# Kernel optimization log

Measured on AMD Instinct MI355X. Metric: run time of the kernel, lower is better.

Reference implementation:

```python
import math
import jax, jax.numpy as jnp
from jax import lax

D_MODEL = 1024
BATCH = 4
SEQ = 8192
DEPTH = 4
DEC_BATCH = 8
DEC_SEQ = 4096

N_MIXERS = 3
ROPE_THETA = 500000.0
NORM_EPS = 1e-6

A_HEADS = 8
A_HEAD_DIM = D_MODEL // (2 * A_HEADS)
A_V_DIM = 2 * A_HEAD_DIM
A_QK_WIDTH = 2 * A_HEADS * A_HEAD_DIM
A_V_WIDTH = A_HEADS * A_V_DIM
A_Q_BLOCK = 128
A_LAYERS = (DEPTH + 2) // N_MIXERS

B_HEADS = 16
B_HEAD_DIM = D_MODEL // B_HEADS
B_PATTERNS = ((128, 1), (512, 4), (2048, 16))
B_GROUPS = len(B_PATTERNS)
B_LAYERS = (DEPTH + 1) // N_MIXERS

C_EXPAND = 128
C_HEADS = D_MODEL // C_EXPAND
C_KEY_DIM = C_EXPAND
C_VAL_DIM = D_MODEL // C_HEADS
C_WIDTH = C_HEADS * C_KEY_DIM
C_VWIDTH = C_HEADS * C_VAL_DIM
C_CHUNK = 64
C_LAYERS = DEPTH // N_MIXERS

D_FF = 2816
CONV_WIDTH = 3


def rms_norm(x, g, eps=NORM_EPS):
    xf = x.astype(jnp.float32)
    y = xf * lax.rsqrt(jnp.mean(xf * xf, axis=-1, keepdims=True) + eps)
    return (y * g.astype(jnp.float32)).astype(x.dtype)


def rope_partial(x, pos):
    hd = x.shape[-1]
    rot = hd // 4
    half = rot // 2
    inv_freq = ROPE_THETA ** (-jnp.arange(half, dtype=jnp.float32) / half)
    ang = pos[:, None] * inv_freq[None, :]
    cos = jnp.cos(ang)[:, None, :]
    sin = jnp.sin(ang)[:, None, :]
    xf = x.astype(jnp.float32)
    x1, x2, rest = xf[..., :half], xf[..., half:rot], xf[..., rot:]
    out = jnp.concatenate([x1 * cos - x2 * sin, x2 * cos + x1 * sin, rest], axis=-1)
    return out.astype(x.dtype)


def diff_lambda_init(layer):
    return 0.8 - 0.6 * math.exp(-0.3 * layer)


def diff_attention(h, w_qkv, lam_vecs, subln_g, w_o, pos, lam_init):
    B, S, _ = h.shape
    q, k, v = jnp.split(h @ w_qkv, [A_QK_WIDTH, 2 * A_QK_WIDTH], axis=-1)
    q = rope_partial(q.reshape(B, S, 2 * A_HEADS, A_HEAD_DIM), pos)
    k = rope_partial(k.reshape(B, S, 2 * A_HEADS, A_HEAD_DIM), pos)
    q = q.reshape(B, S, A_HEADS, 2, A_HEAD_DIM).transpose(0, 2, 3, 1, 4) * (A_HEAD_DIM ** -0.5)
    k = k.reshape(B, S, A_HEADS, 2, A_HEAD_DIM).transpose(0, 2, 3, 1, 4)
    v = v.reshape(B, S, A_HEADS, A_V_DIM).transpose(0, 2, 1, 3)
    lf = lam_vecs.astype(jnp.float32)
    lam = jnp.exp(jnp.sum(lf[0] * lf[1])) - jnp.exp(jnp.sum(lf[2] * lf[3])) + lam_init
    n_blk = S // A_Q_BLOCK
    q_blocks = jnp.moveaxis(q.reshape(B, A_HEADS, 2, n_blk, A_Q_BLOCK, A_HEAD_DIM), 3, 0)

    def attend(qb):
        s = jnp.einsum('bhiqd,bhikd->bhiqk', qb, k).astype(jnp.float32)
        p = jax.nn.softmax(s, axis=-1)
        a = p[:, :, 0] - lam * p[:, :, 1]
        return jnp.einsum('bhqk,bhkv->bhqv', a.astype(v.dtype), v)

    o = lax.map(attend, q_blocks)
    o = jnp.moveaxis(o, 0, 2).reshape(B, A_HEADS, S, A_V_DIM)
    o = rms_norm(o, subln_g, 1e-5) * (1.0 - lam_init)
    o = o.transpose(0, 2, 1, 3).reshape(B, S, A_V_WIDTH)
    return o @ w_o


def dilated_band_attention(q, k, v, dilation, half_w):
    B, S, H, hd = q.shape
    L = S // dilation
    nb = -(-L // half_w)
    Lp = nb * half_w

    def to_residue(t):
        t = t.reshape(B, L, dilation, H, t.shape[-1]).transpose(0, 2, 3, 1, 4)
        return jnp.pad(t, ((0, 0), (0, 0), (0, 0), (0, Lp - L), (0, 0)))

    qb = to_residue(q).reshape(B, dilation, H, nb, half_w, hd)

    def band(t):
        tp = jnp.pad(t, ((0, 0), (0, 0), (0, 0), (half_w, half_w), (0, 0)))
        tp = tp.reshape(B, dilation, H, nb + 2, half_w, hd)
        return jnp.concatenate([tp[:, :, :, :-2], tp[:, :, :, 1:-1], tp[:, :, :, 2:]], axis=4)

    kb = band(to_residue(k))
    vb = band(to_residue(v))
    s = jnp.einsum('brhnqe,brhnke->brhnqk', qb, kb).astype(jnp.float32) * (hd ** -0.5)
    qi = jnp.arange(nb)[:, None] * half_w + jnp.arange(half_w)[None, :]
    ki = jnp.arange(nb)[:, None] * half_w - half_w + jnp.arange(3 * half_w)[None, :]
    valid = ((jnp.abs(qi[:, :, None] - ki[:, None, :]) <= half_w)
             & (ki[:, None, :] >= 0) & (ki[:, None, :] < L))
    s = jnp.where(valid, s, -jnp.inf)
    lse = jax.nn.logsumexp(s, axis=-1)
    p = jnp.exp(s - lse[..., None])
    o = jnp.einsum('brhnqk,brhnke->brhnqe', p.astype(v.dtype), vb)

    def from_residue(t):
        c = t.shape[-1]
        t = t.reshape(B, dilation, H, Lp, c)[:, :, :, :L]
        return t.transpose(0, 3, 1, 2, 4).reshape(B, S, H, c)

    return from_residue(o), from_residue(lse[..., None])[..., 0]


def dilated_mixture_attention(h, w_qkv, w_o, pos):
    B, S, _ = h.shape
    qkv = (h @ w_qkv).reshape(B, S, B_GROUPS, 3, B_HEADS, B_HEAD_DIM)
    outs, lses = [], []
    for g, (window, dilation) in enumerate(B_PATTERNS):
        q = rope_partial(qkv[:, :, g, 0], pos)
        k = rope_partial(qkv[:, :, g, 1], pos)
        o, lse = dilated_band_attention(q, k, qkv[:, :, g, 2], dilation, window // (2 * dilation))
        outs.append(o)
        lses.append(lse)
    wts = jax.nn.softmax(jnp.stack(lses, axis=0), axis=0)
    o = jnp.einsum('gbsh,gbshe->bshe', wts, jnp.stack(outs, axis=0).astype(jnp.float32))
    return o.reshape(B, S, B_HEADS * B_HEAD_DIM).astype(h.dtype) @ w_o


def hgrn_lower_bounds(lb_logits):
    p = jax.nn.softmax(lb_logits.astype(jnp.float32), axis=0)
    return jnp.cumsum(p, axis=0) - p[0]


def gla_chunk_scan(q, k, v, log_f):
    B, T, H, K = q.shape
    V = v.shape[-1]
    n = T // C_CHUNK

    def split(t):
        return t.reshape(B, n, C_CHUNK, H, t.shape[-1]).transpose(1, 0, 3, 2, 4)

    causal = jnp.tril(jnp.ones((C_CHUNK, C_CHUNK), dtype=bool))[:, :, None]

    def step(state, blk):
        qb, kb, vb, gb = blk
        G = jnp.cumsum(gb, axis=2)
        o_inter = jnp.einsum('bhtk,bhkv->bhtv', qb * jnp.exp(G), state)
        decay = jnp.exp(jnp.where(causal, G[:, :, :, None, :] - G[:, :, None, :, :], -jnp.inf))
        scores = jnp.einsum('bhtk,bhsk,bhtsk->bhts', qb, kb, decay)
        o_intra = jnp.einsum('bhts,bhsv->bhtv', scores, vb)
        G_end = G[:, :, -1]
        state = (jnp.exp(G_end)[..., None] * state
                 + jnp.einsum('bhsk,bhsv->bhkv', kb * jnp.exp(G_end[:, :, None] - G), vb))
        return state, o_inter + o_intra

    state0 = jnp.zeros((B, H, K, V), jnp.float32)
    _, o = lax.scan(step, state0, (split(q), split(k), split(v), split(log_f)))
    return o.transpose(1, 0, 3, 2, 4).reshape(B, T, H, V)


def hgrn2_bidirectional(h, w_in, lb, gnorm_g, w_o):
    B, S, _ = h.shape
    q, f_fw, f_bw, i, g = jnp.split(
        (h @ w_in).astype(jnp.float32),
        [C_WIDTH, 2 * C_WIDTH, 3 * C_WIDTH, 3 * C_WIDTH + C_VWIDTH], axis=-1)

    def heads(t, d):
        return t.reshape(B, S, C_HEADS, d)

    q = heads(jax.nn.silu(q), C_KEY_DIM) * (C_KEY_DIM ** -0.5)
    v = heads(i, C_VAL_DIM)
    log_lb = jnp.log(lb)
    log_1m_lb = jnp.log1p(-lb)

    def scan_dir(fz, reverse):
        log_f = heads(jnp.logaddexp(log_lb, log_1m_lb + jax.nn.log_sigmoid(fz)), C_KEY_DIM)
        k = -jnp.expm1(log_f)
        flip = (lambda t: t[:, ::-1]) if reverse else (lambda t: t)
        return flip(gla_chunk_scan(flip(q), flip(k), flip(v), flip(log_f)))

    o = scan_dir(f_fw, False) + scan_dir(f_bw, True)
    o = rms_norm(o, gnorm_g) * jax.nn.silu(heads(g, C_VAL_DIM))
    return o.reshape(B, S, C_VWIDTH).astype(h.dtype) @ w_o


def conv_glu_ffn(x, w_in, conv_w, conv_b, w_out):
    S = x.shape[1]
    u = x @ w_in
    pad = CONV_WIDTH // 2
    up = jnp.pad(u, ((0, 0), (pad, pad), (0, 0)))
    acc = conv_b
    for t in range(CONV_WIDTH):
        acc = acc + up[:, t:t + S] * conv_w[t]
    a, b = jnp.split(acc, 2, axis=-1)
    return (jax.nn.gelu(a, approximate=True) * b) @ w_out


def trunk(x, norm_g, a_w_qkv, a_lambda, a_subln_g, a_w_o, b_w_qkv, b_w_o,
          c_w_in, c_lb_logits, c_gnorm_g, c_w_o, f_w_in, f_conv_w, f_conv_b, f_w_out):
    S = x.shape[1]
    pos = jnp.arange(S, dtype=jnp.float32)
    lbs = hgrn_lower_bounds(c_lb_logits)
    for layer in range(DEPTH):
        kind = layer % N_MIXERS
        j = layer // N_MIXERS
        h = rms_norm(x, norm_g[layer, 0])
        if kind == 0:
            h = diff_attention(h, a_w_qkv[j], a_lambda[j], a_subln_g[j], a_w_o[j], pos,
                               diff_lambda_init(layer))
        elif kind == 1:
            h = dilated_mixture_attention(h, b_w_qkv[j], b_w_o[j], pos)
        else:
            h = hgrn2_bidirectional(h, c_w_in[j], lbs[layer], c_gnorm_g[j], c_w_o[j])
        x = x + rms_norm(h, norm_g[layer, 1])
        h = rms_norm(x, norm_g[layer, 2])
        h = conv_glu_ffn(h, f_w_in[layer], f_conv_w[layer], f_conv_b[layer], f_w_out[layer])
        x = x + rms_norm(h, norm_g[layer, 3])
    return x


def setup_inputs(seed: int = 0) -> dict:
    key = jax.random.key(seed)
    ks = jax.random.split(key, 17)

    def nrm(k, shape, scale):
        return jax.random.normal(k, shape, jnp.float32) * scale

    return {
        'x_prompt': nrm(ks[0], (BATCH, SEQ, D_MODEL), 1.0),
        'x_sample': nrm(ks[1], (DEC_BATCH, DEC_SEQ, D_MODEL), 1.0),
        'norm_g': 1.0 + nrm(ks[2], (DEPTH, 4, D_MODEL), 0.02),
        'a_w_qkv': nrm(ks[3], (A_LAYERS, D_MODEL, 2 * A_QK_WIDTH + A_V_WIDTH), D_MODEL ** -0.5),
        'a_lambda': nrm(ks[4], (A_LAYERS, 4, A_HEAD_DIM), 0.1),
        'a_subln_g': 1.0 + nrm(ks[5], (A_LAYERS, A_V_DIM), 0.02),
        'a_w_o': nrm(ks[6], (A_LAYERS, A_V_WIDTH, D_MODEL), A_V_WIDTH ** -0.5),
        'b_w_qkv': nrm(ks[7], (B_LAYERS, D_MODEL, B_GROUPS * 3 * B_HEADS * B_HEAD_DIM), D_MODEL ** -0.5),
        'b_w_o': nrm(ks[8], (B_LAYERS, B_HEADS * B_HEAD_DIM, D_MODEL), (B_HEADS * B_HEAD_DIM) ** -0.5),
        'c_w_in': nrm(ks[9], (C_LAYERS, D_MODEL, 3 * C_WIDTH + 2 * C_VWIDTH), D_MODEL ** -0.5),
        'c_lb_logits': nrm(ks[10], (DEPTH, C_WIDTH), 0.1),
        'c_gnorm_g': 1.0 + nrm(ks[11], (C_LAYERS, C_VAL_DIM), 0.02),
        'c_w_o': nrm(ks[12], (C_LAYERS, C_VWIDTH, D_MODEL), C_VWIDTH ** -0.5),
        'f_w_in': nrm(ks[13], (DEPTH, D_MODEL, 2 * D_FF), D_MODEL ** -0.5),
        'f_conv_w': nrm(ks[14], (DEPTH, CONV_WIDTH, 2 * D_FF), CONV_WIDTH ** -0.5),
        'f_conv_b': nrm(ks[15], (DEPTH, 2 * D_FF), 0.01),
        'f_w_out': nrm(ks[16], (DEPTH, D_FF, D_MODEL), D_FF ** -0.5),
    }


def reference(x_prompt, x_sample, norm_g, a_w_qkv, a_lambda, a_subln_g, a_w_o, b_w_qkv, b_w_o,
              c_w_in, c_lb_logits, c_gnorm_g, c_w_o, f_w_in, f_conv_w, f_conv_b, f_w_out):
    y_prompt = trunk(x_prompt, norm_g, a_w_qkv, a_lambda, a_subln_g, a_w_o, b_w_qkv, b_w_o,
                     c_w_in, c_lb_logits, c_gnorm_g, c_w_o, f_w_in, f_conv_w, f_conv_b, f_w_out)
# ... rest of the reference not shown
```

## Files before the change

### kernel.hip

```cpp
#include <hip/hip_runtime.h>
#include <hip/hip_cooperative_groups.h>
#include <cstdio>
#include <cstdint>
#include <cmath>
namespace cg = cooperative_groups;
namespace pg8 {
#define PG8_LAS __attribute__((address_space(3)))
typedef unsigned short bf16_t;
typedef short bf16x8 __attribute__((ext_vector_type(8)));
typedef float f32x4 __attribute__((ext_vector_type(4)));
typedef unsigned u32x4 __attribute__((ext_vector_type(4)));
constexpr int BM = 256, BK = 64, HALF = 128, HTB = HALF * BK * 2  , STAGE_BYTES = 8 * HTB, NXCD = 8, WGM = 8;

__host__ __device__ __forceinline__ int lds_byte(int r, int c) { const int st = (r >> 4) * 2 + (c >> 5), rr = r & 15, cc = c & 31, ob = rr * 64 + cc * 2; return st * 1024 + (ob ^ (((ob >> 9) & 1) << 5)); }
__host__ __device__ __forceinline__ void stage_rc(int b, int& R, int& C) { const int st = b / 1024, sb = b % 1024, swz = sb ^ (((sb >> 9) & 1) << 5); R = (st >> 1) * 16 + swz / 64; C = (st & 1) * 32 + (swz % 64) / 2; }
__host__ __device__ __forceinline__ int perm32(int rho) { const int n = rho >> 4, i = rho & 15; return 8 * (i >> 2) + 4 * n + (i & 3); }

struct Unit { int pm, pn; };
struct Gemm { const bf16_t* A; const bf16_t* Bt; int M, N, K; };

struct StaticOrder {
    int nM, nN, nwg, G, c;
    __host__ __device__ void init(int M, int N, int G_, int c_) { nM = M / BM; nN = N / BM; nwg = nM * nN; G = G_; c = c_; }
    __host__ __device__ bool next(int i, Unit& u) const {
// ... 237 lines not shown
            }
        }
        if constexpr (ALIGN_EPI) { if (wr == 0) PG8_BAR; }
        if constexpr (!Epi::AFTER_DRAIN) { E(acc, cur, wr, wc, fr, fq); S.done(cur); }
        if (!has_next) break;
#pragma unroll
        for (int a = 0; a < 2; ++a)
#pragma unroll
            for (int b = 0; b < 2; ++b)
#pragma unroll
                for (int m = 0; m < 4; ++m)
#pragma unroll
                    for (int n = 0; n < 2; ++n) acc[a][b][m][n] = (f32x4){0.f, 0.f, 0.f, 0.f};
        cur = nxt; cA = nA; cB = nB; ++ui;
        if constexpr (ALIGN_EPI) { if (wr == 1) PG8_BAR; }
    }
    PG8_WAIT_V(0);
    if constexpr (!ALIGN_EPI) { if (wr == 0) PG8_BAR; }
    PG8_BAR;
    if constexpr (Epi::AFTER_DRAIN) { E.fused(acc, cur, wr, wc, fr, fq, lds, wid, lane); S.done(cur); }
#undef PG8_SA
#undef PG8_SB
#undef PG8_STAGE
#undef PG8_LDA
#undef PG8_LDB
#undef PG8_MMA
#undef PG8_WAIT_V
#undef PG8_WAIT_L
#undef PG8_BAR
#undef PG8_SCHED
}
}

#define LAS __attribute__((address_space(3)))
typedef unsigned short bf16_t;
typedef short bf16x8 __attribute__((ext_vector_type(8)));
typedef short s16x4 __attribute__((ext_vector_type(4)));
typedef float f32x16 __attribute__((ext_vector_type(16)));
typedef float f32x4 __attribute__((ext_vector_type(4)));
typedef float f32x2 __attribute__((ext_vector_type(2)));
typedef unsigned u32x4 __attribute__((ext_vector_type(4)));
typedef unsigned u32x2 __attribute__((ext_vector_type(2)));
typedef __bf16 bf16x2_t __attribute__((ext_vector_type(2)));
typedef LAS unsigned char* ldsp;

constexpr int M_TOK = 65536, MH = 32768, DM = 1024, DFF = 2816;
constexpr float C2 = 0.125f * 1.4426950408889634f;
constexpr size_t MiB = 1u << 20;
constexpr size_t WS_ROPE = 0;
constexpr size_t WS_OML = 512 * 1024;
constexpr size_t WS_BAR = 768 * 1024;
constexpr size_t WS_W = 1 * MiB;
constexpr size_t WS_H = 117 * MiB;
constexpr size_t WS_Y = 245 * MiB;
constexpr size_t WS_BIG = 373 * MiB;
constexpr size_t WS_END = 1013 * MiB;
constexpr size_t WE_AQKV = 0, WE_AO = WE_AQKV + 2ull * 3072 * 1024, WE_BQKV = WE_AO + 2ull * 1024 * 1024, WE_BO = WE_BQKV + 9216ull * 1024,
                 WE_CIN = WE_BO + 1024ull * 1024, WE_CO = WE_CIN + 5120ull * 1024, WE_FIN = WE_CO + 1024ull * 1024, WE_FOUT = WE_FIN + 4ull * 5632 * 1024,
                 WE_END = WE_FOUT + 4ull * 2816 * 1024;
static_assert(WE_END * 2 <= 116 * MiB, "weights fit");

struct Params { const float* in[17]; float* out; unsigned char* ws; double invf[8]; int pad0, pad1; };

__device__ __forceinline__ float bflo(unsigned u) { return __uint_as_float(u << 16); }
__device__ __forceinline__ float bfhi(unsigned u) { return __uint_as_float(u & 0xffff0000u); }
__device__ __forceinline__ unsigned pkbf(float lo, float hi) { f32x2 v = {lo, hi}; bf16x2_t b = __builtin_convertvector(v, bf16x2_t); return __builtin_bit_cast(unsigned, b); }
__device__ __forceinline__ float dppf(float v, int ctrl_xor1) { return v; }
#define DPPF(v, ctrl) __builtin_bit_cast(float, __builtin_amdgcn_update_dpp(0, __builtin_bit_cast(int, (v)), (ctrl), 0xf, 0xf, false))
__device__ __forceinline__ float swap16_sum(float m) { auto rr = __builtin_amdgcn_permlane16_swap(__float_as_uint(m), __float_as_uint(m), false, false); return __uint_as_float(rr[0]) + __uint_as_float(rr[1]); }
__device__ __forceinline__ float swap32_sum(float m) { auto rr = __builtin_amdgcn_permlane32_swap(__float_as_uint(m), __float_as_uint(m), false, false); return __uint_as_float(rr[0]) + __uint_as_float(rr[1]); }
__device__ __forceinline__ float wave_sum(float v) {
  v += DPPF(v, 0xB1); v += DPPF(v, 0x4E); v += DPPF(v, 0x124); v += DPPF(v, 0x128);
  v = swap16_sum(v); v = swap32_sum(v);
  return v;
}
__device__ __forceinline__ int fresh_tid() { int t = threadIdx.x; asm volatile("" : "+v"(t)); return t; }
typedef const Params __attribute__((address_space(4)))* CParamsPtr;
__device__ __forceinline__ CParamsPtr kargs() { CParamsPtr kp = (CParamsPtr)__builtin_amdgcn_kernarg_segment_ptr(); asm volatile("" : "+s"(kp)); return kp; }
__device__ __forceinline__ float half_swap_max(float m) { auto rr = __builtin_amdgcn_permlane32_swap(__float_as_uint(m), __float_as_uint(m), false, false); return fmaxf(__uint_as_float(rr[0]), __uint_as_float(rr[1])); }
__device__ __forceinline__ float half_swap_sum(float m) { auto rr = __builtin_amdgcn_permlane32_swap(__float_as_uint(m), __float_as_uint(m), false, false); return __uint_as_float(rr[0]) + __uint_as_float(rr[1]); }

__device__ __forceinline__ void transpose_item(const float* W, int K, int N, bf16_t* WT, LAS float* scr, int item, int lane, bool glu) {
  const int nblk = N / 32, kb = item / nblk, nb = item % nblk, k0 = 64 * kb, n0 = 32 * nb;
#pragma unroll
  for (int i = 0; i < 8; ++i) { const int kk = 8 * i + (lane >> 3), nq = 4 * (lane & 7); const f32x4 v = *(const f32x4*)(W + (size_t)(k0 + kk) * N + n0 + nq);
    scr[kk * 33 + nq] = v.x; scr[kk * 33 + nq + 1] = v.y; scr[kk * 33 + nq + 2] = v.z; scr[kk * 33 + nq + 3] = v.w; }
  asm volatile("s_waitcnt lgkmcnt(0)" ::: "memory");
  const int c = lane & 7;
#pragma unroll
  for (int j = 0; j < 4; ++j) { const int n = (lane >> 3) + 8 * j; const LAS float* s = scr + (8 * c) * 33 + n;
    u32x4 o; o.x = pkbf(s[0 * 33], s[1 * 33]); o.y = pkbf(s[2 * 33], s[3 * 33]); o.z = pkbf(s[4 * 33], s[5 * 33]); o.w = pkbf(s[6 * 33], s[7 * 33]);
    int nr = n0 + n; if (glu) { const int bj = nr >= 2816 ? 1 : 0, cc = nr - 2816 * bj; nr = 256 * (cc >> 7) + 128 * bj + (cc & 127); }
    *(u32x4*)(WT + (size_t)nr * K + k0 + 8 * c) = o; }
  asm volatile("s_waitcnt lgkmcnt(0)" ::: "memory");
}
__device__ __forceinline__ void transpose_mat(const float* W, int K, int N, bf16_t* WT, LAS float* scr, int gw, int ngw, int lane, bool glu) {
  const int items = (K / 64) * (N / 32);
  for (int it = gw; it < items; it += ngw) transpose_item(W, K, N, WT, scr, it, lane, glu);
}

__device__ __forceinline__ float row_rstd(const f32x4 (&v)[4], float eps) {
  float s = 0.f;
#pragma unroll
  for (int j = 0; j < 4; ++j) s += (v[j].x * v[j].x + v[j].y * v[j].y) + (v[j].z * v[j].z + v[j].w * v[j].w);
  return rsqrtf(wave_sum(s) * (1.f / 1024.f) + eps);
}
__device__ __forceinline__ void store_h_row(bf16_t* hrow, const f32x4 (&v)[4], float rstd, const float* g, int lane) {
#pragma unroll
  for (int j = 0; j < 4; ++j) { const f32x4 gg = *(const f32x4*)(g + 4 * lane + 256 * j);
    u32x2 w; w.x = pkbf(v[j].x * rstd * gg.x, v[j].y * rstd * gg.y); w.y = pkbf(v[j].z * rstd * gg.z, v[j].w * rstd * gg.w);
    *(u32x2*)(hrow + 4 * lane + 256 * j) = w; }
}
__device__ __forceinline__ void phase_init_norm(const float* xp, const float* xs, float* x, bf16_t* H, const float* g, int gw, int ngw, int lane) {
  for (int m = gw; m < M_TOK; m += ngw) {
    const float* src = (m < MH) ? xp + (size_t)m * DM : xs + (size_t)(m - MH) * DM;
    f32x4 v[4];
#pragma unroll
    for (int j = 0; j < 4; ++j) v[j] = *(const f32x4*)(src + 4 * lane + 256 * j);
    store_h_row(H + (size_t)m * DM, v, row_rstd(v, 1e-6f), g, lane);
  }
}
__device__ __forceinline__ void phase_res_norm(const bf16_t* Y, float* x, bf16_t* H, const float* gA, const float* gB, int gw, int ngw, int lane, const float* xp, const float* xs) {
  for (int m = gw; m < M_TOK; m += ngw) {
    bf16_t* xb = (bf16_t*)((char*)x + (size_t)m * 4096 + 2048);
    f32x4 y[4], v[4];
#pragma unroll
    for (int j = 0; j < 4; ++j) { const u32x2 w = *(const u32x2*)(Y + (size_t)m * DM + 4 * lane + 256 * j); y[j] = (f32x4){bflo(w.x), bfhi(w.x), bflo(w.y), bfhi(w.y)}; }
    if (xp) { const float* xsrc = (m < MH) ? xp + (size_t)m * DM : xs + (size_t)(m - MH) * DM;
#pragma unroll
      for (int j = 0; j < 4; ++j) v[j] = *(const f32x4*)(xsrc + 4 * lane + 256 * j);
    } else {
#pragma unroll
      for (int j = 0; j < 4; ++j) { const u32x2 w = *(const u32x2*)(xb + 4 * lane + 256 * j); v[j] = (f32x4){bflo(w.x), bfhi(w.x), bflo(w.y), bfhi(w.y)}; }
    }
    const float ry = row_rstd(y, 1e-6f);
#pragma unroll
    for (int j = 0; j < 4; ++j) { const f32x4 gg = *(const f32x4*)(gA + 4 * lane + 256 * j); v[j] = v[j] + y[j] * ry * gg; }
    if (gB) {
#pragma unroll
      for (int j = 0; j < 4; ++j) { u32x2 w; w.x = pkbf(v[j].x, v[j].y); w.y = pkbf(v[j].z, v[j].w); *(u32x2*)(xb + 4 * lane + 256 * j) = w; }
      store_h_row(H + (size_t)m * DM, v, row_rstd(v, 1e-6f), gB, lane);
    } else {
#pragma unroll
      for (int j = 0; j < 4; ++j) *(f32x4*)(x + (size_t)m * DM + 4 * lane + 256 * j) = v[j];
    }
  }
}

__device__ __forceinline__ void rope_seg(bf16_t* pp, int pos, float sc, const float* rope, int lane) {
  u32x4 a = *(const u32x4*)pp, b = *(const u32x4*)(pp + 8);
  float x1[8] = {bflo(a.x), bfhi(a.x), bflo(a.y), bfhi(a.y), bflo(a.z), bfhi(a.z), bflo(a.w), bfhi(a.w)};
  float x2[8] = {bflo(b.x), bfhi(b.x), bflo(b.y), bfhi(b.y), bflo(b.z), bfhi(b.z), bflo(b.w), bfhi(b.w)};
  if ((lane & 3) == 0) { const float* cs = rope + (size_t)pos * 16;
#pragma unroll
    for (int i = 0; i < 8; ++i) { const float c = cs[i], s = cs[8 + i]; const float u = x1[i] * c - x2[i] * s, w = x2[i] * c + x1[i] * s; x1[i] = u; x2[i] = w; } }
  a.x = pkbf(x1[0] * sc, x1[1] * sc); a.y = pkbf(x1[2] * sc, x1[3] * sc); a.z = pkbf(x1[4] * sc, x1[5] * sc); a.w = pkbf(x1[6] * sc, x1[7] * sc);
  b.x = pkbf(x2[0] * sc, x2[1] * sc); b.y = pkbf(x2[2] * sc, x2[3] * sc); b.z = pkbf(x2[4] * sc, x2[5] * sc); b.w = pkbf(x2[6] * sc, x2[7] * sc);
  *(u32x4*)pp = a; *(u32x4*)(pp + 8) = b;
}

__device__ __forceinline__ s16x4 vtr(ldsp p) { typedef short v4i16_t __attribute__((ext_vector_type(4))); return __builtin_bit_cast(s16x4, __builtin_amdgcn_ds_read_tr16_b64_v4i16((LAS v4i16_t*)p)); }
__device__ __forceinline__ int voffa(int row, int ch) { return 2048 * (row >> 3) + 512 * (ch >> 2) + 64 * (row & 7) + 16 * ((ch & 3) ^ ((row >> 2) & 3)); }
__device__ __forceinline__ int koff(int row, int ch) { return 128 * row + ((ch ^ ((row >> 1) & 7)) << 4); }
__device__ __forceinline__ f32x16 qk_block(ldsp Kt, const int (&ko)[4], const bf16x8 (&qf)[4]) {
  f32x16 acc = {0.f, 0.f, 0.f, 0.f, 0.f, 0.f, 0.f, 0.f, 0.f, 0.f, 0.f, 0.f, 0.f, 0.f, 0.f, 0.f};
#pragma unroll
  for (int ds = 0; ds < 4; ++ds) { const bf16x8 kf = *(const LAS bf16x8*)(Kt + ko[ds]); acc = __builtin_amdgcn_mfma_f32_32x32x16_bf16(kf, qf[ds], acc, 0, 0, 0); }
  return acc;
}
__device__ __forceinline__ void k_load(bf16x8 (&kf)[4], ldsp Kt, const int (&ko)[4]) {
#pragma unroll
  for (int ds = 0; ds < 4; ++ds) kf[ds] = *(const LAS bf16x8*)(Kt + ko[ds]);
}
__device__ __forceinline__ f32x16 qk_frag(const bf16x8 (&kf)[4], const bf16x8 (&qf)[4]) {
  f32x16 acc = {0.f, 0.f, 0.f, 0.f, 0.f, 0.f, 0.f, 0.f, 0.f, 0.f, 0.f, 0.f, 0.f, 0.f, 0.f, 0.f};
#pragma unroll
  for (int ds = 0; ds < 4; ++ds) acc = __builtin_amdgcn_mfma_f32_32x32x16_bf16(kf[ds], qf[ds], acc, 0, 0, 0);
  return acc;
}
constexpr float BIGSUM = 1.0995116e12f;
template <int NDB> __device__ __forceinline__ void softmax_block(f32x16& s, float& m, float& l, f32x16 (&o)[NDB], bf16x8 (&p)[2]) {
  if (__all(m == 0.f)) {
#pragma unroll
    for (int r = 0; r < 16; ++r) s[r] = __builtin_amdgcn_exp2f(s[r]);
  } else {
#pragma unroll
    for (int r = 0; r < 16; ++r) s[r] = __builtin_amdgcn_exp2f(s[r] - m);
  }
  float sum = 0.f;
#pragma unroll
  for (int r = 0; r < 16; ++r) sum += s[r];
  const float tot = half_swap_sum(sum);
  if (__any(!(tot <= BIGSUM))) {
    float mx = s[0];
#pragma unroll
    for (int r = 1; r < 16; ++r) mx = fmaxf(mx, s[r]);
    mx = half_swap_max(mx);
    const float dl = (tot <= BIGSUM) ? 0.f : __log2f(fminf(mx, 3.0e38f)); m += dl;
    const float f = __builtin_amdgcn_exp2f(-dl); l *= f; sum *= f;
#pragma unroll
    for (int r = 0; r < 16; ++r) s[r] *= f;
#pragma unroll
    for (int d = 0; d < NDB; ++d)
#pragma unroll
      for (int r = 0; r < 16; ++r) o[d][r] *= f;
  }
  l += sum;
  u32x4 w0, w1;
  w0.x = pkbf(s[0], s[1]); w0.y = pkbf(s[2], s[3]); w0.z = pkbf(s[4], s[5]); w0.w = pkbf(s[6], s[7]);
  w1.x = pkbf(s[8], s[9]); w1.y = pkbf(s[10], s[11]); w1.z = pkbf(s[12], s[13]); w1.w = pkbf(s[14], s[15]);
  p[0] = __builtin_bit_cast(bf16x8, w0); p[1] = __builtin_bit_cast(bf16x8, w1);
}
template <int DV, bool TWO> __device__ __forceinline__ void pv_block(ldsp Vt, int vb0, int vb1, const bf16x8 (&p0)[2], const bf16x8 (&p1)[2], f32x16 (&o0)[DV / 32], f32x16 (&o1)[DV / 32]) {
  constexpr int NDB = DV / 32, NST = 2 * NDB;
#define PV_I0(i) ((DV == 128) ? 2048 * (2 * ((i) / NDB)) + 512 * ((i) % NDB) : 128 * (16 * ((i) / NDB)) + 64 * ((i) % NDB))
#define PV_I1(i) ((DV == 128) ? 2048 * (2 * ((i) / NDB) + 1) + 512 * ((i) % NDB) : 128 * (16 * ((i) / NDB) + 8) + 64 * ((i) % NDB))
#define PV_RD(dl, dh, i) do { asm volatile("ds_read_b64_tr_b16 %0, %1 offset:%c2" : "=&v"(dl) : "v"(a0), "i"(PV_I0(i)) : "memory"); \
                              asm volatile("ds_read_b64_tr_b16 %0, %1 offset:%c2" : "=&v"(dh) : "v"(a1), "i"(PV_I1(i)) : "memory"); } while (0)
  const unsigned a0 = (unsigned)(unsigned long)(Vt + vb0), a1 = (unsigned)(unsigned long)(Vt + vb1);
  s16x4 lo[2], hh[2];
  PV_RD(lo[0], hh[0], 0);
#pragma unroll
  for (int i = 0; i < NST; ++i) {
    if (i + 1 < NST) { PV_RD(lo[(i + 1) & 1], hh[(i + 1) & 1], i + 1); asm volatile("s_waitcnt lgkmcnt(2)" ::: "memory"); }
    else asm volatile("s_waitcnt lgkmcnt(0)" ::: "memory");
    __builtin_amdgcn_sched_barrier(0);
    const s16x4 l_ = lo[i & 1], h_ = hh[i & 1];
// ... 545 lines not shown

__device__ __forceinline__ void xcd_barrier(const XcdBarrier& b) {
    asm volatile("s_waitcnt vmcnt(0)" ::: "memory");
    __syncthreads();
    if (threadIdx.x == 0) {
        unsigned* bar = b.bar;
        __builtin_amdgcn_s_waitcnt(0);
        unsigned nloc = b.st[0], nx = b.st[1];
        if (nloc == 0u) { xcd_barrier_complete(bar, b.x, nloc, nx); b.st[0] = nloc; b.st[1] = nx; }
        const unsigned old = xb_add(&bar[XB_XSUB(b.x)], 1u);
        const unsigned gen = old / nloc;
        if (old + 1u == (gen + 1u) * nloc) {
            __builtin_amdgcn_fence(__ATOMIC_RELEASE, "agent");
            asm volatile("s_waitcnt vmcnt(0)" ::: "memory");
            const unsigned og = xb_add(&bar[XB_TOP], 1u);
            const unsigned tg = og / nx;
            if (og + 1u == (tg + 1u) * nx) xb_add(&bar[XB_TOPGEN], 1u);
            else XB_SPIN(xb_ld(&bar[XB_TOPGEN]) == tg, bar);
            __builtin_amdgcn_fence(__ATOMIC_ACQUIRE, "agent");
            xb_add(&bar[XB_XGEN(b.x)], 1u);
            asm volatile("s_waitcnt vmcnt(0)" ::: "memory");
        } else {
            XB_SPIN(xb_ld(&bar[XB_XGEN(b.x)]) == gen, bar);
            __builtin_amdgcn_fence(__ATOMIC_ACQUIRE, "agent");
            asm volatile("s_waitcnt vmcnt(0)" ::: "memory");
        }
    }
    __syncthreads();
}

typedef pg8::EpiBf16<0> EpiP;
enum { OP_GEMM = 0, OP_ROPE_DIFF, OP_DIFF_ATTN, OP_RES_NORM, OP_ROPE_DIL, OP_DIL_ATTN, OP_DIL_COMB, OP_HG_GATES, OP_HG_SCAN, OP_HG_COMB, OP_CONVGLU, OP_GEMM_FFN, OP_END };
struct Step { int op; int half; const bf16_t* A; const bf16_t* Bt; bf16_t* O; int M, N, K, ldc, split; const bf16_t* Yin; int gA, gB; int mode, tok0; };
__device__ __forceinline__ Step get_step(int layer, int s, unsigned char* ws) {
  bf16_t* W = (bf16_t*)(ws + WS_W); bf16_t* H = (bf16_t*)(ws + WS_H); bf16_t* Y = (bf16_t*)(ws + WS_Y); bf16_t* BIG = (bf16_t*)(ws + WS_BIG);
  const int kind = layer % 3, j = layer / 3;
  Step st; st.op = OP_END; st.half = 0; st.A = H; st.Bt = W; st.O = Y; st.M = M_TOK; st.N = 1024; st.K = 1024; st.ldc = 1024; st.split = 0; st.Yin = Y; st.gA = 0; st.gB = -1; st.mode = 0; st.tok0 = 0;
  const int nmix = (kind == 0) ? 3 : (kind == 1) ? 7 : 4;
  if (s < nmix) {
    if (kind == 2) {
      if (s == 0) { st.op = OP_GEMM; st.A = H; st.Bt = W + WE_CIN; st.O = BIG; st.N = 5120; st.ldc = 5120; st.mode = 2; }
      else if (s == 1) st.op = OP_HG_SCAN;
      else if (s == 2) st.op = OP_HG_COMB;
      else { st.op = OP_GEMM; st.A = Y; st.Bt = W + WE_CO; st.O = H; }
    } else if (kind == 0) {
      if (s == 0) { st.op = OP_GEMM; st.A = H; st.Bt = W + WE_AQKV + (size_t)j * 3072 * 1024; st.O = BIG; st.N = 3072; st.split = 1024; st.mode = 1; }
      else if (s == 1) st.op = OP_DIFF_ATTN;
      else { st.op = OP_GEMM; st.A = H; st.Bt = W + WE_AO + (size_t)j * 1024 * 1024; st.O = Y; }
    } else {
      if (s == 6) { st.op = OP_GEMM; st.A = Y; st.Bt = W + WE_BO; st.O = H; }
      else { const int half = s / 3, q = s % 3; st.half = half;
        if (q == 0) { st.op = OP_GEMM; st.A = H + (size_t)half * MH * DM; st.Bt = W + WE_BQKV; st.O = BIG; st.M = MH; st.N = 9216; st.ldc = 9216; st.mode = 1; st.tok0 = half * MH; }
        else st.op = (q == 1) ? OP_DIL_ATTN : OP_DIL_COMB; }
    }
    return st;
  }
  const int f = s - nmix;
  bf16_t* U = Y; bf16_t* Gb = Y + 352ull * MiB / 2;
  if (f == 0) { st.op = OP_RES_NORM; st.Yin = (kind == 0) ? Y : H; st.gA = layer * 4 + 1; st.gB = layer * 4 + 2; }
  else if (f == 1) { st.op = OP_GEMM_FFN; st.A = H - 1024; st.Bt = W + WE_FIN + (size_t)layer * 5632 * 1024; st.O = Gb; st.M = 265 * 256; st.N = 5632; }
  else if (f == 2) { st.op = OP_GEMM; st.A = Gb; st.Bt = W + WE_FOUT + (size_t)layer * 1024 * 2816; st.O = Y; st.K = 2816; }
  else if (f == 3) { st.op = OP_RES_NORM; st.Yin = Y; st.gA = layer * 4 + 3; st.gB = (layer < 3) ? (layer + 1) * 4 : -1; }
  return st;
}

__global__ void __launch_bounds__(512) fwd_megakernel(Params p) {
  extern __shared__ __attribute__((aligned(16))) unsigned char lds_raw[];
  cg::grid_group grid = cg::this_grid();
  ldsp lds = (ldsp)lds_raw;
  const int G = gridDim.x, ngw = G * 8, ngt = G * 512;
  if (threadIdx.x < 2) *(LAS unsigned*)(lds + 131072 + 256 + 4 * threadIdx.x) = 0u;
  __syncthreads();
#define FRESH() const int tid = fresh_tid(), lane = tid & 63, wave = tid >> 6, gw = blockIdx.x * 8 + wave, gt = blockIdx.x * 512 + tid; (void)lane; (void)wave; (void)gw; (void)gt
  unsigned char* ws = kargs()->ws;
  float* x = kargs()->out;
  float* rope = (float*)(ws + WS_ROPE); float* oml = (float*)(ws + WS_OML);
  bf16_t* W = (bf16_t*)(ws + WS_W); bf16_t* H = (bf16_t*)(ws + WS_H); bf16_t* Y = (bf16_t*)(ws + WS_Y); bf16_t* BIG = (bf16_t*)(ws + WS_BIG);
#define norm_g (kargs()->in[2])

  {
    FRESH();
    LAS float* scr = (LAS float*)(lds + wave * 16384);
#pragma unroll 1
    for (int it = __builtin_amdgcn_readfirstlane(gw); it < 29184; it += ngw) {
      const float* src; bf16_t* dst; int K = 1024, N = 1024, li = it; bool glu = false;
      const CParamsPtr ka_ = kargs();
      if (li < 3072) { const int j = li / 1536; li -= j * 1536; src = ka_->in[3] + (size_t)j * 1024 * 3072; dst = W + WE_AQKV + (size_t)j * 3072 * 1024; N = 3072; }
      else if ((li -= 3072) < 1024) { const int j = li / 512; li -= j * 512; src = ka_->in[6] + (size_t)j * 1024 * 1024; dst = W + WE_AO + (size_t)j * 1024 * 1024; }
      else if ((li -= 1024) < 4608) { src = ka_->in[7]; dst = W + WE_BQKV; N = 9216; }
      else if ((li -= 4608) < 512) { src = ka_->in[8]; dst = W + WE_BO; }
      else if ((li -= 512) < 2560) { src = ka_->in[9]; dst = W + WE_CIN; N = 5120; }
      else if ((li -= 2560) < 512) { src = ka_->in[12]; dst = W + WE_CO; }
      else if ((li -= 512) < 11264) { const int l = li / 2816; li -= l * 2816; src = ka_->in[13] + (size_t)l * 1024 * 5632; dst = W + WE_FIN + (size_t)l * 5632 * 1024; N = 5632; glu = true; }
      else { li -= 11264; const int l = li / 1408; li -= l * 1408; src = ka_->in[16] + (size_t)l * 2816 * 1024; dst = W + WE_FOUT + (size_t)l * 1024 * 2816; K = 2816; }
      transpose_item(src, K, N, dst, scr, li, lane, glu);
    }
    for (int i = gt; i < 8192 * 8; i += ngt) { const int pos = i >> 3, f = i & 7; const double rev = (double)pos * kargs()->invf[f] * 0.15915494309189535; const float fr = (float)(rev - floor(rev));
      rope[pos * 16 + f] = __builtin_amdgcn_cosf(fr); rope[pos * 16 + 8 + f] = __builtin_amdgcn_sinf(fr); }
    for (int i = gt; i < 1024; i += ngt) { const float* lg = kargs()->in[10]; const float a0 = lg[i], a1 = lg[1024 + i], a2 = lg[2048 + i], a3 = lg[3072 + i]; const float mx = fmaxf(fmaxf(a0, a1), fmaxf(a2, a3));
      const float e0 = __expf(a0 - mx), e1 = __expf(a1 - mx), e2 = __expf(a2 - mx), e3 = __expf(a3 - mx); oml[i] = 1.f - (e1 + e2) / (e0 + e1 + e2 + e3); }
    phase_init_norm(kargs()->in[0], kargs()->in[1], x, H, norm_g, gw, ngw, lane);
  }
  grid.sync();
  XcdBarrier xbar = xcd_barrier_post((unsigned*)(ws + WS_BAR), (volatile LAS unsigned*)(lds + 131072 + 256));

#pragma unroll 1
  for (int layer = 0; layer < 4; ++layer) {
#pragma unroll 1
#ifdef PROBE_DUP_OP
    for (int s = 0, rep_ = 0; s < 16; ) {
#else
    for (int s = 0; s < 16; ++s) {
#endif
      const Step st = get_step(layer, s, ws);
      if (st.op == OP_END) break;
#ifdef PROBE_REPEAT_OP
      for (int rep_ = 0; rep_ < ((st.op == PROBE_REPEAT_OP) ? 2 : 1); ++rep_) {
#endif
      switch (st.op) {
        case OP_GEMM: {
          pg8::EpiAct E{st.O, st.ldc, st.split, (size_t)M_TOK * DM, st.mode, rope, st.tok0, C2};
          int gM = st.M, gN = st.N, gK = st.K, gG = G, gB = (int)blockIdx.x; asm volatile("" : "+s"(gM), "+s"(gN), "+s"(gK), "+s"(gG), "+s"(gB));
          pg8::Gemm g{st.A, st.Bt, gM, gN, gK}; pg8::StaticOrder S; S.init(gM, gN, gG, gB);
          pg8::gemm_phase<pg8::EpiAct, pg8::StaticOrder, true, true>(lds, g, S, E);
        } break;
        case OP_GEMM_FFN: {
          int ly = layer; asm volatile("" : "+s"(ly));
          pg8::EpiConvGlu E{st.O, kargs()->in[14] + (size_t)ly * 3 * 5632, kargs()->in[15] + (size_t)ly * 5632};
          int gM = st.M, gN = st.N, gK = st.K, gG = G, gB = (int)blockIdx.x; asm volatile("" : "+s"(gM), "+s"(gN), "+s"(gK), "+s"(gG), "+s"(gB));
          pg8::Gemm g{st.A, st.Bt, gM, gN, gK}; pg8::StaticOrder S; S.init(gM, gN, gG, gB);
          pg8::gemm_phase<pg8::EpiConvGlu, pg8::StaticOrder, true, true, true>(lds, g, S, E);
        } break;
        case OP_ROPE_DIFF: { FRESH(); bf16_t* Qb = BIG; bf16_t* Kb = BIG + (size_t)M_TOK * DM;
          for (int it = gw; it < M_TOK * 2; it += ngw) { const int row = it >> 1, sg = it & 1; const int pos = (row < MH) ? (row & 8191) : (row & 4095);
            rope_seg((sg ? Kb : Qb) + (size_t)row * DM + 16 * lane, pos, sg ? 1.f : C2, rope, lane); } } break;
        case OP_DIFF_ATTN: { int ly = layer; asm volatile("" : "+s"(ly)); const int j = ly / 3; const float lam_init = __builtin_bit_cast(float, (ly == 0) ? 0x3e4ccccd : 0x3f0e59d5), osc_l = __builtin_bit_cast(float, (ly == 0) ? 0x3f4ccccd : 0x3ee34c57);
          phase_diff_attn(lds, BIG, BIG + (size_t)M_TOK * DM, BIG + 2 * (size_t)M_TOK * DM, H, kargs()->in[4] + j * 256, kargs()->in[5] + j * 128, lam_init, osc_l); } break;
        case OP_RES_NORM: { FRESH(); const bool first_ = (st.gA == 1); phase_res_norm(st.Yin, x, H, norm_g + st.gA * 1024, st.gB >= 0 ? norm_g + st.gB * 1024 : nullptr, gw, ngw, lane, first_ ? kargs()->in[0] : nullptr, first_ ? kargs()->in[1] : nullptr); } break;
        case OP_ROPE_DIL: { FRESH();
          for (int it = gw; it < MH * 6; it += ngw) { const int row = it / 6, sg = it % 6; const int tok = st.half * MH + row; const int pos = (tok < MH) ? (tok & 8191) : (tok & 4095);
            rope_seg(BIG + (size_t)row * 9216 + (sg >> 1) * 3072 + (sg & 1) * 1024 + 16 * lane, pos, (sg & 1) ? 1.f : C2, rope, lane); } } break;
        case OP_DIL_ATTN: { float* LSE = (float*)(BIG + (size_t)MH * 9216);
#pragma unroll 1
          for (int u = blockIdx.x; u < 6144; u += G) dil_unit(lds, BIG, LSE, st.half, u); } break;
        case OP_DIL_COMB: { FRESH(); phase_dil_combine(BIG, (const float*)(BIG + (size_t)MH * 9216), Y + (size_t)st.half * MH * DM, gw, ngw, lane); } break;
        case OP_HG_GATES: { FRESH(); phase_hgrn_gates(BIG, gt, ngt); } break;
        case OP_HG_SCAN: {
#pragma unroll 1
          for (int c = blockIdx.x; c < 192; c += G) hgrn_chain(lds, BIG, Y, H, oml, c); } break;
        case OP_HG_COMB: { FRESH(); phase_hgrn_combine(BIG, Y, H, Y, kargs()->in[11], gw, ngw, lane); } break;
        case OP_CONVGLU: { FRESH(); phase_convglu(Y, Y + 352ull * MiB / 2 + (size_t)st.half * MH * DFF, kargs()->in[14] + (size_t)layer * 3 * 5632, kargs()->in[15] + (size_t)layer * 5632, st.half, gt, ngt); } break;
        default: break;
      }
      xcd_barrier(xbar);
#ifdef PROBE_DUP_OP
      if (st.op == PROBE_DUP_OP && rep_ == 0) rep_ = 1; else { rep_ = 0; ++s; }
#endif
#ifdef PROBE_REPEAT_OP
      }
#endif
    }
  }
}

constexpr int LDS_BYTES = 147456;
extern "C" void kernel_launch(void* const* d_in, const int* in_sizes, int n_in, void* d_out, int out_size, void* d_ws, size_t ws_size, hipStream_t stream) {
  static int grid = 0;
  if (grid == 0) {
    if (n_in != 17 || ws_size < WS_END) { fprintf(stderr, "kernel_launch: unexpected n_in %d / ws %zu\n", n_in, ws_size); grid = -1; return; }
    int dev = 0, cus = 0;
    if (hipGetDevice(&dev) != hipSuccess || hipDeviceGetAttribute(&cus, hipDeviceAttributeMultiprocessorCount, dev) != hipSuccess) { grid = -1; return; }
    if (hipFuncSetAttribute((const void*)fwd_megakernel, hipFuncAttributeMaxDynamicSharedMemorySize, LDS_BYTES) != hipSuccess) { fprintf(stderr, "hipFuncSetAttribute failed\n"); grid = -1; return; }
    grid = cus;
  }
  if (grid < 0) return;
  if (hipMemsetAsync((char*)d_ws + WS_BAR, 0, XCD_BAR_WORDS * 4, stream) != hipSuccess) { fprintf(stderr, "kernel_launch: memset of the barrier words failed\n"); return; }
  Params p{};
  for (int i = 0; i < 17; ++i) p.in[i] = (const float*)d_in[i];
// ... 7 lines not shown
```

Baseline: 15.04 ms.

## Rework weight transpose loads, per-matrix transpose loop, and residual-norm vector widths

```diff
diff --git a/kernel.hip b/kernel.hip
--- a/kernel.hip
+++ b/kernel.hip
@@ -343,9 +343,8 @@
 
 __device__ __forceinline__ void transpose_item(const float* W, int K, int N, bf16_t* WT, LAS float* scr, int item, int lane, bool glu) {
   const int nblk = N / 32, kb = item / nblk, nb = item % nblk, k0 = 64 * kb, n0 = 32 * nb;
-#pragma unroll
-  for (int i = 0; i < 8; ++i) { const int kk = 8 * i + (lane >> 3), nq = 4 * (lane & 7); const f32x4 v = *(const f32x4*)(W + (size_t)(k0 + kk) * N + n0 + nq);
-    scr[kk * 33 + nq] = v.x; scr[kk * 33 + nq + 1] = v.y; scr[kk * 33 + nq + 2] = v.z; scr[kk * 33 + nq + 3] = v.w; }
+#pragma unroll 8
+  for (int i = 0; i < 32; ++i) { const int kk = 2 * i + (lane >> 5); scr[kk * 33 + (lane & 31)] = W[(size_t)(k0 + kk) * N + n0 + (lane & 31)]; }
   asm volatile("s_waitcnt lgkmcnt(0)" ::: "memory");
   const int c = lane & 7;
 #pragma unroll
@@ -384,26 +383,42 @@
 __device__ __forceinline__ void phase_res_norm(const bf16_t* Y, float* x, bf16_t* H, const float* gA, const float* gB, int gw, int ngw, int lane, const float* xp, const float* xs) {
   for (int m = gw; m < M_TOK; m += ngw) {
     bf16_t* xb = (bf16_t*)((char*)x + (size_t)m * 4096 + 2048);
-    f32x4 y[4], v[4];
-#pragma unroll
-    for (int j = 0; j < 4; ++j) { const u32x2 w = *(const u32x2*)(Y + (size_t)m * DM + 4 * lane + 256 * j); y[j] = (f32x4){bflo(w.x), bfhi(w.x), bflo(w.y), bfhi(w.y)}; }
+    float y[2][8], v[2][8];
+#pragma unroll
+    for (int j = 0; j < 2; ++j) { const u32x4 w = *(const u32x4*)(Y + (size_t)m * DM + 8 * lane + 512 * j);
+      y[j][0] = bflo(w.x); y[j][1] = bfhi(w.x); y[j][2] = bflo(w.y); y[j][3] = bfhi(w.y); y[j][4] = bflo(w.z); y[j][5] = bfhi(w.z); y[j][6] = bflo(w.w); y[j][7] = bfhi(w.w); }
     if (xp) { const float* xsrc = (m < MH) ? xp + (size_t)m * DM : xs + (size_t)(m - MH) * DM;
 #pragma unroll
-      for (int j = 0; j < 4; ++j) v[j] = *(const f32x4*)(xsrc + 4 * lane + 256 * j);
+      for (int j = 0; j < 2; ++j) { const f32x4 a = *(const f32x4*)(xsrc + 8 * lane + 512 * j), c = *(const f32x4*)(xsrc + 8 * lane + 512 * j + 4);
+        v[j][0] = a.x; v[j][1] = a.y; v[j][2] = a.z; v[j][3] = a.w; v[j][4] = c.x; v[j][5] = c.y; v[j][6] = c.z; v[j][7] = c.w; }
     } else {
 #pragma unroll
-      for (int j = 0; j < 4; ++j) { const u32x2 w = *(const u32x2*)(xb + 4 * lane + 256 * j); v[j] = (f32x4){bflo(w.x), bfhi(w.x), bflo(w.y), bfhi(w.y)}; }
-    }
-    const float ry = row_rstd(y, 1e-6f);
-#pragma unroll
-    for (int j = 0; j < 4; ++j) { const f32x4 gg = *(const f32x4*)(gA + 4 * lane + 256 * j); v[j] = v[j] + y[j] * ry * gg; }
+      for (int j = 0; j < 2; ++j) { const u32x4 w = *(const u32x4*)(xb + 8 * lane + 512 * j);
+        v[j][0] = bflo(w.x); v[j][1] = bfhi(w.x); v[j][2] = bflo(w.y); v[j][3] = bfhi(w.y); v[j][4] = bflo(w.z); v[j][5] = bfhi(w.z); v[j][6] = bflo(w.w); v[j][7] = bfhi(w.w); }
+    }
+    float sy = 0.f;
+#pragma unroll
+    for (int j = 0; j < 2; ++j)
+#pragma unroll
+      for (int e = 0; e < 8; ++e) sy += y[j][e] * y[j][e];
+    const float ry = rsqrtf(wave_sum(sy) * (1.f / 1024.f) + 1e-6f);
+    float sv = 0.f;
+#pragma unroll
+    for (int j = 0; j < 2; ++j) { const f32x4 g0 = *(const f32x4*)(gA + 8 * lane + 512 * j), g1 = *(const f32x4*)(gA + 8 * lane + 512 * j + 4);
+      const float gg[8] = {g0.x, g0.y, g0.z, g0.w, g1.x, g1.y, g1.z, g1.w};
+#pragma unroll
+      for (int e = 0; e < 8; ++e) { v[j][e] += y[j][e] * ry * gg[e]; sv += v[j][e] * v[j][e]; } }
     if (gB) {
-#pragma unroll
-      for (int j = 0; j < 4; ++j) { u32x2 w; w.x = pkbf(v[j].x, v[j].y); w.y = pkbf(v[j].z, v[j].w); *(u32x2*)(xb + 4 * lane + 256 * j) = w; }
-      store_h_row(H + (size_t)m * DM, v, row_rstd(v, 1e-6f), gB, lane);
+      const float rx = rsqrtf(wave_sum(sv) * (1.f / 1024.f) + 1e-6f);
+#pragma unroll
+      for (int j = 0; j < 2; ++j) { const f32x4 g0 = *(const f32x4*)(gB + 8 * lane + 512 * j), g1 = *(const f32x4*)(gB + 8 * lane + 512 * j + 4);
+        u32x4 w; w.x = pkbf(v[j][0], v[j][1]); w.y = pkbf(v[j][2], v[j][3]); w.z = pkbf(v[j][4], v[j][5]); w.w = pkbf(v[j][6], v[j][7]);
+        *(u32x4*)(xb + 8 * lane + 512 * j) = w;
+        u32x4 h; h.x = pkbf(v[j][0] * rx * g0.x, v[j][1] * rx * g0.y); h.y = pkbf(v[j][2] * rx * g0.z, v[j][3] * rx * g0.w); h.z = pkbf(v[j][4] * rx * g1.x, v[j][5] * rx * g1.y); h.w = pkbf(v[j][6] * rx * g1.z, v[j][7] * rx * g1.w);
+        *(u32x4*)(H + (size_t)m * DM + 8 * lane + 512 * j) = h; }
     } else {
 #pragma unroll
-      for (int j = 0; j < 4; ++j) *(f32x4*)(x + (size_t)m * DM + 4 * lane + 256 * j) = v[j];
+      for (int j = 0; j < 2; ++j) { *(f32x4*)(x + (size_t)m * DM + 8 * lane + 512 * j) = (f32x4){v[j][0], v[j][1], v[j][2], v[j][3]}; *(f32x4*)(x + (size_t)m * DM + 8 * lane + 512 * j + 4) = (f32x4){v[j][4], v[j][5], v[j][6], v[j][7]}; }
     }
   }
 }
@@ -1115,18 +1130,17 @@
     FRESH();
     LAS float* scr = (LAS float*)(lds + wave * 16384);
 #pragma unroll 1
-    for (int it = __builtin_amdgcn_readfirstlane(gw); it < 29184; it += ngw) {
-      const float* src; bf16_t* dst; int K = 1024, N = 1024, li = it; bool glu = false;
-      const CParamsPtr ka_ = kargs();
-      if (li < 3072) { const int j = li / 1536; li -= j * 1536; src = ka_->in[3] + (size_t)j * 1024 * 3072; dst = W + WE_AQKV + (size_t)j * 3072 * 1024; N = 3072; }
-      else if ((li -= 3072) < 1024) { const int j = li / 512; li -= j * 512; src = ka_->in[6] + (size_t)j * 1024 * 1024; dst = W + WE_AO + (size_t)j * 1024 * 1024; }
-      else if ((li -= 1024) < 4608) { src = ka_->in[7]; dst = W + WE_BQKV; N = 9216; }
-      else if ((li -= 4608) < 512) { src = ka_->in[8]; dst = W + WE_BO; }
-      else if ((li -= 512) < 2560) { src = ka_->in[9]; dst = W + WE_CIN; N = 5120; }
-      else if ((li -= 2560) < 512) { src = ka_->in[12]; dst = W + WE_CO; }
-      else if ((li -= 512) < 11264) { const int l = li / 2816; li -= l * 2816; src = ka_->in[13] + (size_t)l * 1024 * 5632; dst = W + WE_FIN + (size_t)l * 5632 * 1024; N = 5632; glu = true; }
-      else { li -= 11264; const int l = li / 1408; li -= l * 1408; src = ka_->in[16] + (size_t)l * 2816 * 1024; dst = W + WE_FOUT + (size_t)l * 1024 * 2816; K = 2816; }
-      transpose_item(src, K, N, dst, scr, li, lane, glu);
+    for (int mi = 0; mi < 16; ++mi) {
+      const float* src; bf16_t* dst; int K = 1024, N = 1024;
+      if (mi < 2) { src = kargs()->in[3] + (size_t)mi * 1024 * 3072; dst = W + WE_AQKV + (size_t)mi * 3072 * 1024; N = 3072; }
+      else if (mi < 4) { src = kargs()->in[6] + (size_t)(mi - 2) * 1024 * 1024; dst = W + WE_AO + (size_t)(mi - 2) * 1024 * 1024; }
+      else if (mi == 4) { src = kargs()->in[7]; dst = W + WE_BQKV; N = 9216; }
+      else if (mi == 5) { src = kargs()->in[8]; dst = W + WE_BO; }
+      else if (mi == 6) { src = kargs()->in[9]; dst = W + WE_CIN; N = 5120; }
+      else if (mi == 7) { src = kargs()->in[12]; dst = W + WE_CO; }
+      else if (mi < 12) { src = kargs()->in[13] + (size_t)(mi - 8) * 1024 * 5632; dst = W + WE_FIN + (size_t)(mi - 8) * 5632 * 1024; N = 5632; }
+      else { src = kargs()->in[16] + (size_t)(mi - 12) * 2816 * 1024; dst = W + WE_FOUT + (size_t)(mi - 12) * 1024 * 2816; K = 2816; }
+      transpose_mat(src, K, N, dst, scr, gw, ngw, lane, mi >= 8 && mi < 12);
     }
     for (int i = gt; i < 8192 * 8; i += ngt) { const int pos = i >> 3, f = i & 7; const double rev = (double)pos * kargs()->invf[f] * 0.15915494309189535; const float fr = (float)(rev - floor(rev));
       rope[pos * 16 + f] = __builtin_amdgcn_cosf(fr); rope[pos * 16 + 8 + f] = __builtin_amdgcn_sinf(fr); }
```

Result: no change. 14.92 ms (-0.8%).
